# Performance work log

Measured on AMD Instinct MI355X. Metric: run time of the kernel, lower is better.

The kernel has to match this reference:

```python
"""Hybrid bidirectional encoder trunk: 4 interleaved layers (HGRN2 -> 2-D neighbourhood attention -> MLA -> HGRN2).

Each layer: x += 0.5*SwiGLU(RMSNorm(x)); x += Mixer_(i mod 3)(RMSNorm(x)); x += 0.5*SwiGLU(RMSNorm(x)).
Input x: (BATCH, SEQ, D_MODEL) float32. Output: (BATCH, SEQ, D_MODEL).
"""
import jax, jax.numpy as jnp
from jax import lax
import numpy as np

D_MODEL = 1024
BATCH = 8
SEQ = 4096
DEPTH = 4

N_MIXERS = 3
GRID_W = 64
D_FF = 2816
NORM_EPS = 1e-6
HG_HEADS = 8
HG_DK = D_MODEL // HG_HEADS
HG_DV = D_MODEL // HG_HEADS
HG_CHUNK = 16
NA_HEADS = 16
NA_HEAD_DIM = D_MODEL // NA_HEADS
NA_WIN_R = 8
NA_WIN_C = 16
MLA_HEADS = 16
MLA_Q_LORA = 768
MLA_KV_LORA = 256
MLA_NOPE = 64
MLA_ROPE = 32
MLA_V = 64
ROPE_THETA = 10000.0
Q_BLOCK = 128
N_A = (DEPTH + 2) // 3
N_B = (DEPTH + 1) // 3
N_C = DEPTH // 3
NEG_INF = -1e30


def _rms_norm(x, g):
    xf = x.astype(jnp.float32)
    y = xf * lax.rsqrt(jnp.mean(xf * xf, axis=-1, keepdims=True) + NORM_EPS)
    return (y * g.astype(jnp.float32)).astype(x.dtype)


def _swiglu(x, w_gu, w_down):
    g, u = jnp.split(x @ w_gu, 2, axis=-1)
    return (jax.nn.silu(g) * u) @ w_down


def _rope(x, pos):
    half = x.shape[-1] // 2
    inv_freq = ROPE_THETA ** (-jnp.arange(half, dtype=jnp.float32) / half)
    ang = pos.astype(jnp.float32)[:, None] * inv_freq[None, :]
    cos = jnp.cos(ang)[:, None, :]
    sin = jnp.sin(ang)[:, None, :]
    xf = x.astype(jnp.float32)
    x1, x2 = xf[..., :half], xf[..., half:]
    return jnp.concatenate([x1 * cos - x2 * sin, x2 * cos + x1 * sin], axis=-1).astype(x.dtype)


def _gla_chunk_scan(q, k, v, logf):
    H, T, dk = q.shape
    dv = v.shape[-1]
    n = T // HG_CHUNK
    q = q.reshape(H, n, HG_CHUNK, dk)
    k = k.reshape(H, n, HG_CHUNK, dk)
    v = v.reshape(H, n, HG_CHUNK, dv)
    b = jnp.cumsum(logf.reshape(H, n, HG_CHUNK, dk), axis=2)
    tri = np.tril(np.ones((HG_CHUNK, HG_CHUNK), dtype=bool))[:, :, None]
    diff = b[:, :, :, None, :] - b[:, :, None, :, :]
    decay = jnp.where(tri, jnp.exp(jnp.where(tri, diff, 0.0)), 0.0)
    attn = jnp.einsum('hntd,hntsd,hnsd->hnts', q, decay, k)
    o_intra = jnp.einsum('hnts,hnsv->hntv', attn, v)
    b_last = b[:, :, -1, :]
    q_inter = q * jnp.exp(b)
    k_inter = k * jnp.exp(b_last[:, :, None, :] - b)
    chunk_kv = jnp.einsum('hncd,hncv->hndv', k_inter, v)

    def step(state, inp):
        q_c, dl, kv_c = inp
        o_c = jnp.einsum('hcd,hdv->hcv', q_c, state)
        state = jnp.exp(dl)[..., None] * state + kv_c
        return state, o_c

    s0 = jnp.zeros((H, dk, dv), q.dtype)
    _, o_inter = lax.scan(step, s0, (q_inter.transpose(1, 0, 2, 3), b_last.transpose(1, 0, 2), chunk_kv.transpose(1, 0, 2, 3)))
    o = o_intra + o_inter.transpose(1, 0, 2, 3)
    return o.reshape(H, T, dv)


def _hgrn2_mixer(h, w_in, g_norm, w_out, lb):
    B, T, _ = h.shape
    q, zf, zb, i, g = jnp.split(h @ w_in, 5, axis=-1)

    def to_heads(t, d):
        return t.reshape(B, T, HG_HEADS, d).transpose(0, 2, 1, 3).astype(jnp.float32)

    lbh = lb.astype(jnp.float32).reshape(HG_HEADS, 1, HG_DK)
    log_lb = jnp.log(lbh)
    log_1m_lb = jnp.log1p(-lbh)

    def forget(z):
        logf = jnp.logaddexp(log_lb, log_1m_lb + jax.nn.log_sigmoid(to_heads(z, HG_DK)))
        return 1.0 - jnp.exp(logf), logf

    k_f, logf_f = forget(zf)
    k_b, logf_b = forget(zb)
    qh = to_heads(q, HG_DK) * (HG_DK ** -0.5)
    vh = to_heads(i, HG_DV)

    def per_seq(a):
        q_s, kf_s, lf_s, kb_s, lbw_s, v_s = a
        fwd = _gla_chunk_scan(q_s, kf_s, v_s, lf_s)
        bwd = _gla_chunk_scan(q_s[:, ::-1], kb_s[:, ::-1], v_s[:, ::-1], lbw_s[:, ::-1])[:, ::-1]
        return fwd + bwd

    o = lax.map(per_seq, (qh, k_f, logf_f, k_b, logf_b, vh))
    o = o.transpose(0, 2, 1, 3)
    gh = g.reshape(B, T, HG_HEADS, HG_DV).astype(jnp.float32)
    o = _rms_norm(o, g_norm) * jax.nn.silu(gh)
    return o.reshape(B, T, D_MODEL).astype(h.dtype) @ w_out


def _na_mixer(h, w_in, q_norm, k_norm, rpb, w_out):
    B, T, _ = h.shape
    rows = T // GRID_W
    win_r = min(NA_WIN_R, rows)
    q, k, v = jnp.split(h @ w_in, 3, axis=-1)
    shp = (B, rows, GRID_W, NA_HEADS, NA_HEAD_DIM)
    q = _rms_norm(q.reshape(shp), q_norm)
    k = _rms_norm(k.reshape(shp), k_norm)
    v = v.reshape(shp)
    cols = np.arange(GRID_W)
    col_start = np.clip(cols - NA_WIN_C // 2, 0, GRID_W - NA_WIN_C)
    col_mask = (cols[None, :] >= col_start[:, None]) & (cols[None, :] < col_start[:, None] + NA_WIN_C)
    col_off = np.clip(cols[None, :] - cols[:, None] + NA_WIN_C - 1, 0, 2 * NA_WIN_C - 2)
    rpb_cols = rpb.astype(jnp.float32)[:, :, col_off]
    scale = NA_HEAD_DIM ** -0.5

    def attend_row(r):
        r0 = jnp.clip(r - win_r // 2, 0, rows - win_r)
        q_r = lax.dynamic_index_in_dim(q, r, axis=1, keepdims=False)
        k_blk = lax.dynamic_slice_in_dim(k, r0, win_r, axis=1)
        v_blk = lax.dynamic_slice_in_dim(v, r0, win_r, axis=1)
        s = jnp.einsum('bqhd,brkhd->bhqrk', q_r, k_blk).astype(jnp.float32) * scale
        row_off = r0 + jnp.arange(win_r) - r + NA_WIN_R - 1
        bias = jnp.take(rpb_cols, row_off, axis=1).transpose(0, 2, 1, 3)
        s = jnp.where(col_mask[:, None, :], s + bias, NEG_INF)
        p = jax.nn.softmax(s.reshape(B, NA_HEADS, GRID_W, win_r * GRID_W), axis=-1)
        p = p.reshape(B, NA_HEADS, GRID_W, win_r, GRID_W).astype(v.dtype)
        return jnp.einsum('bhqrk,brkhd->bqhd', p, v_blk)

    o = lax.map(attend_row, jnp.arange(rows))
    o = o.transpose(1, 0, 2, 3, 4).reshape(B, T, D_MODEL)
    return o @ w_out


def _dense_attention_blocks(q, k, v):
    B, T, H, dqk = q.shape
    n_blk = T // Q_BLOCK
    scale = dqk ** -0.5
    q_blocks = q.reshape(B, n_blk, Q_BLOCK, H, dqk).transpose(1, 0, 2, 3, 4)

    def attend(q_b):
        s = jnp.einsum('bqhd,bkhd->bhqk', q_b, k).astype(jnp.float32) * scale
        p = jax.nn.softmax(s, axis=-1).astype(v.dtype)
        return jnp.einsum('bhqk,bkhd->bqhd', p, v)

    o = lax.map(attend, q_blocks)
    return o.transpose(1, 0, 2, 3, 4).reshape(B, T, H * v.shape[-1])


def _mla_mixer(h, w_in, q_a_norm, w_uq, kv_a_norm, w_ukv, q_norm, k_norm, w_out):
    B, T, _ = h.shape
    c = h @ w_in
    c_q = c[..., :MLA_Q_LORA]
    c_kv = c[..., MLA_Q_LORA:MLA_Q_LORA + MLA_KV_LORA]
    k_rope = c[..., MLA_Q_LORA + MLA_KV_LORA:]
    q = (_rms_norm(c_q, q_a_norm) @ w_uq).reshape(B, T, MLA_HEADS, MLA_NOPE + MLA_ROPE)
    kv = (_rms_norm(c_kv, kv_a_norm) @ w_ukv).reshape(B, T, MLA_HEADS, MLA_NOPE + MLA_V)
    k_rope = jnp.broadcast_to(k_rope[:, :, None, :], (B, T, MLA_HEADS, MLA_ROPE))
    k = jnp.concatenate([kv[..., :MLA_NOPE], k_rope], axis=-1)
    v = kv[..., MLA_NOPE:]
    q = _rms_norm(q, q_norm)
    k = _rms_norm(k, k_norm)
    pos = jnp.arange(T)
    q = jnp.concatenate([q[..., :MLA_NOPE], _rope(q[..., MLA_NOPE:], pos)], axis=-1)
    k = jnp.concatenate([k[..., :MLA_NOPE], _rope(k[..., MLA_NOPE:], pos)], axis=-1)
    return _dense_attention_blocks(q, k, v) @ w_out


def setup_inputs(seed: int = 0) -> dict:
    key = jax.random.key(seed)
    ks = iter(jax.random.split(key, 32))

    def nrm(shape, scale):
        return jax.random.normal(next(ks), shape, jnp.float32) * scale

    def gain(shape):
        return 1.0 + nrm(shape, 0.02)

    D = D_MODEL
    qk_dim = MLA_NOPE + MLA_ROPE
    return {
        'x': nrm((BATCH, SEQ, D), 1.0),
        'ffn1_norm': gain((DEPTH, D)),
        'ffn1_w_gu': nrm((DEPTH, D, 2 * D_FF), D ** -0.5),
        'ffn1_w_down': nrm((DEPTH, D_FF, D), D_FF ** -0.5),
        'mix_norm': gain((DEPTH, D)),
        'ffn2_norm': gain((DEPTH, D)),
        'ffn2_w_gu': nrm((DEPTH, D, 2 * D_FF), D ** -0.5),
        'ffn2_w_down': nrm((DEPTH, D_FF, D), D_FF ** -0.5),
        'hg_lb_logits': nrm((DEPTH, HG_HEADS * HG_DK), 0.5),
        'hg_w_in': nrm((N_A, D, 5 * D), D ** -0.5),
        'hg_g_norm': gain((N_A, HG_DV)),
        'hg_w_out': nrm((N_A, D, D), D ** -0.5),
        'na_w_in': nrm((N_B, D, 3 * D), D ** -0.5),
        'na_q_norm': gain((N_B, NA_HEAD_DIM)),
        'na_k_norm': gain((N_B, NA_HEAD_DIM)),
        'na_rpb': nrm((N_B, NA_HEADS, 2 * NA_WIN_R - 1, 2 * NA_WIN_C - 1), 0.2),
        'na_w_out': nrm((N_B, D, D), D ** -0.5),
        'mla_w_in': nrm((N_C, D, MLA_Q_LORA + MLA_KV_LORA + MLA_ROPE), D ** -0.5),
        'mla_q_a_norm': gain((N_C, MLA_Q_LORA)),
        'mla_w_uq': nrm((N_C, MLA_Q_LORA, MLA_HEADS * qk_dim), MLA_Q_LORA ** -0.5),
        'mla_kv_a_norm': gain((N_C, MLA_KV_LORA)),
        'mla_w_ukv': nrm((N_C, MLA_KV_LORA, MLA_HEADS * (MLA_NOPE + MLA_V)), MLA_KV_LORA ** -0.5),
        'mla_q_norm': gain((N_C, qk_dim)),
        'mla_k_norm': gain((N_C, qk_dim)),
        'mla_w_out': nrm((N_C, MLA_HEADS * MLA_V, D), (MLA_HEADS * MLA_V) ** -0.5),
    }


def reference(x, ffn1_norm, ffn1_w_gu, ffn1_w_down, mix_norm, ffn2_norm, ffn2_w_gu, ffn2_w_down,
              hg_lb_logits, hg_w_in, hg_g_norm, hg_w_out,
              na_w_in, na_q_norm, na_k_norm, na_rpb, na_w_out,
              mla_w_in, mla_q_a_norm, mla_w_uq, mla_kv_a_norm, mla_w_ukv, mla_q_norm, mla_k_norm, mla_w_out):
    gam = jnp.cumsum(jax.nn.softmax(hg_lb_logits.astype(jnp.float32), axis=0), axis=0)
    lb_all = gam - gam[0:1]
    ia = ib = ic = 0
    for layer in range(DEPTH):
        x = x + 0.5 * _swiglu(_rms_norm(x, ffn1_norm[layer]), ffn1_w_gu[layer], ffn1_w_down[layer])
        h = _rms_norm(x, mix_norm[layer])
        kind = layer % N_MIXERS
        if kind == 0:
            y = _hgrn2_mixer(h, hg_w_in[ia], hg_g_norm[ia], hg_w_out[ia], lb_all[layer])
            ia += 1
        elif kind == 1:
            y = _na_mixer(h, na_w_in[ib], na_q_norm[ib], na_k_norm[ib], na_rpb[ib], na_w_out[ib])
            ib += 1
        else:
            y = _mla_mixer(h, mla_w_in[ic], mla_q_a_norm[ic], mla_w_uq[ic], mla_kv_a_norm[ic], mla_w_ukv[ic],
                           mla_q_norm[ic], mla_k_norm[ic], mla_w_out[ic])
            ic += 1
        x = x + y
        x = x + 0.5 * _swiglu(_rms_norm(x, ffn2_norm[layer]), ffn2_w_gu[layer], ffn2_w_down[layer])
    return x
```

## Files before the change

kernel.hip:

```cpp
#include <hip/hip_runtime.h>
#include <hip/hip_cooperative_groups.h>
#include <cstdio>
#include <cstdint>
namespace cg = cooperative_groups;

#ifndef MULTI_LAUNCH
#define MULTI_LAUNCH 0
#endif

typedef unsigned short u16;
typedef unsigned int u32;
using bf16x8 = __attribute__((ext_vector_type(8))) short;
using bf16x4 = __attribute__((ext_vector_type(4))) short;
using f32x4 = __attribute__((ext_vector_type(4))) float;
using u32x2 = __attribute__((ext_vector_type(2))) unsigned int;
using u32x4 = __attribute__((ext_vector_type(4))) unsigned int;

#define DI __device__ __forceinline__
#define MFMA32(a, b, c) __builtin_amdgcn_mfma_f32_16x16x32_bf16((a), (b), (c), 0, 0, 0)

constexpr int MTOK = 32768;
constexpr float EPS = 1e-6f;
constexpr float LOG2E = 1.4426950408889634f;

// ... 239 lines not shown
#pragma unroll
          for (int j = 0; j < G_MT; ++j) acc[i][j] = zero4();
        ck = 0; ++cj;
      }
    }
#undef G_ISSUE
  }
  __syncthreads();
}

struct EpiSwiglu {
  u16* act;
  DI void operator()(f32x4 (&acc)[4][G_MT], int mb, int nb, int fr, int fq) const {
#pragma unroll
    for (int mt = 0; mt < G_MT; ++mt) {
      const int m = mb + mt * 16 + fr;
#pragma unroll
      for (int np = 0; np < 2; ++np) {
        const f32x4 g = acc[2 * np][mt], u = acc[2 * np + 1][mt];
        f32x4 r;
#pragma unroll
        for (int j = 0; j < 4; ++j) r[j] = siluf_(g[j]) * u[j];
        const int jc = (nb >> 1) + np * 16 + fq * 4;
        *(u32x2*)(act + (size_t)m * 2816 + jc) = pack4(r);
      }
    }
  }
};

struct EpiResid {
  float* X; float scale;
  DI void operator()(f32x4 (&acc)[4][G_MT], int mb, int nb, int fr, int fq) const {
#pragma unroll
    for (int mt = 0; mt < G_MT; ++mt) {
      const int m = mb + mt * 16 + fr;
#pragma unroll
      for (int nt = 0; nt < 4; ++nt) {
        f32x4* ptr = (f32x4*)(X + (size_t)m * 1024 + nb + nt * 16 + fq * 4);
        f32x4 v = *ptr;
        v += acc[nt][mt] * scale;
        *ptr = v;
      }
    }
  }
};

struct EpiStore {
  u16* out; int ldo; int nmax;
  DI void operator()(f32x4 (&acc)[4][G_MT], int mb, int nb, int fr, int fq) const {
#pragma unroll
    for (int mt = 0; mt < G_MT; ++mt) {
      const int m = mb + mt * 16 + fr;
#pragma unroll
      for (int nt = 0; nt < 4; ++nt) {
        const int n = nb + nt * 16 + fq * 4;
        if (n < nmax) *(u32x2*)(out + (size_t)m * ldo + n) = pack4(acc[nt][mt]);
      }
    }
  }
};

struct EpiHgIn {
  u16 *Q, *LFf, *LFb, *V, *G; const float* lb;
  DI void operator()(f32x4 (&acc)[4][G_MT], int mb, int nb, int fr, int fq) const {
    const int seg = nb >> 10, c0 = nb & 1023;
    u16* dst = seg == 0 ? Q : seg == 1 ? LFf : seg == 2 ? LFb : seg == 3 ? V : G;
#pragma unroll
    for (int mt = 0; mt < G_MT; ++mt) {
      const int m = mb + mt * 16 + fr;
#pragma unroll
      for (int nt = 0; nt < 4; ++nt) {
        const int c = c0 + nt * 16 + fq * 4;
        f32x4 a = acc[nt][mt], r;
        if (seg == 0) r = a * 0.08838834764831845f;
        else if (seg == 3) r = a;
        else if (seg == 4) {
#pragma unroll
          for (int j = 0; j < 4; ++j) r[j] = siluf_(a[j]);
        } else {
          const f32x4 l4 = *(const f32x4*)(lb + c);
#pragma unroll
          for (int j = 0; j < 4; ++j) {
            float z = fminf(fmaxf(a[j], -30.f), 30.f);
            float f = l4[j] + (1.f - l4[j]) * sigmoidf_(z);
            r[j] = __logf(f);
          }
        }
        *(u32x2*)(dst + (size_t)m * 1024 + c) = pack4(r);
      }
    }
  }
};

struct EpiNaIn {
  u16 *Q, *K, *VT; const float *qn, *kn;
  DI void operator()(f32x4 (&acc)[4][G_MT], int mb, int nb, int fr, int fq) const {
    const int seg = nb >> 10, h = (nb & 1023) >> 6;
    if (seg < 2) {
      u16* dst = seg == 0 ? Q : K;
      const float* gn = seg == 0 ? qn : kn;
      const float sc = seg == 0 ? 0.125f * LOG2E : 1.f;
#pragma unroll
      for (int mt = 0; mt < G_MT; ++mt) {
        const int m = mb + mt * 16 + fr;
        float ss = 0.f;
#pragma unroll
        for (int nt = 0; nt < 4; ++nt)
#pragma unroll
          for (int j = 0; j < 4; ++j) ss += acc[nt][mt][j] * acc[nt][mt][j];
        ss += __shfl_xor(ss, 16); ss += __shfl_xor(ss, 32);
        const float rstd = rsqrtf(ss * (1.f / 64.f) + EPS) * sc;
#pragma unroll
        for (int nt = 0; nt < 4; ++nt) {
          const int d = nt * 16 + fq * 4;
          const f32x4 g4 = *(const f32x4*)(gn + d);
          f32x4 r = acc[nt][mt] * rstd * g4;
          *(u32x2*)(dst + (size_t)m * 1024 + h * 64 + d) = pack4(r);
        }
      }
    } else {
#pragma unroll
      for (int mt = 0; mt < G_MT; ++mt) {
        const int m = mb + mt * 16 + fr;
        const int b = m >> 12, t = m & 4095;
#pragma unroll
        for (int nt = 0; nt < 4; ++nt)
#pragma unroll
          for (int j = 0; j < 4; ++j) {
            const int d = nt * 16 + fq * 4 + j;
            VT[((size_t)((b * 16 + h) * 64 + d)) * 4096 + t] = (u16)f2bf(acc[nt][mt][j]);
          }
      }
    }
  }
};

struct HgBufs {
  u16 *Q, *LFf, *LFb, *V, *G, *QIf, *QIb, *KITf, *KITb, *VTc, *OI, *OF, *OB, *Y;
  float *DECf, *DECb;
};

DI void hg_prep_phase(const HgBufs& hb, char* smem) {
  u32x4 rq, rf, rb, rv;
  {
    const int item0 = blockIdx.x, tid0 = otid();
    if (item0 < 8192) {
      const size_t g0 = ((size_t)(item0 >> 11) * 4096 + ((item0 >> 3) & 255) * 16 + (tid0 >> 4)) * 1024 + (item0 & 7) * 128 + (tid0 & 15) * 8;
      rq = *(const u32x4*)(hb.Q + g0); rf = *(const u32x4*)(hb.LFf + g0); rb = *(const u32x4*)(hb.LFb + g0); rv = *(const u32x4*)(hb.V + g0);
    }
  }
  for (int item = blockIdx.x; item < 8192; item += gridDim.x) {
  const int h = item & 7, n = (item >> 3) & 255, b = item >> 11;
  float* sq = (float*)smem; float* sbf = sq + 2112; float* sbb = sbf + 2112; float* skf = sbb + 2112;
  float* skb = skf + 2112; float* sv = skb + 2112; float* sA = sv + 2112;
  const int tid = otid();
  const int row = tid >> 4, c8 = (tid & 15) * 8;
  const size_t tok0 = (size_t)b * 4096 + n * 16;
  const size_t gidx = (tok0 + row) * 1024 + h * 128 + c8;
  {
#pragma unroll
    for (int e = 0; e < 8; ++e) {
      const int o = row * 132 + c8 + e;
      const float lf = bfget(rf, e), lb_ = bfget(rb, e);
      sq[o] = bfget(rq, e); sbf[o] = lf; sbb[o] = lb_;
      skf[o] = 1.f - __expf(lf); skb[o] = 1.f - __expf(lb_); sv[o] = bfget(rv, e);
    }
  }
  {
    const int nx = item + gridDim.x;
    if (nx < 8192) {
      const size_t g1 = ((size_t)(nx >> 11) * 4096 + ((nx >> 3) & 255) * 16 + row) * 1024 + (nx & 7) * 128 + c8;
      rq = *(const u32x4*)(hb.Q + g1); rf = *(const u32x4*)(hb.LFf + g1); rb = *(const u32x4*)(hb.LFb + g1); rv = *(const u32x4*)(hb.V + g1);
    }
  }
  __syncthreads();
  if (tid < 128) {
    const int d = tid; float a = 0.f;
#pragma unroll
    for (int t = 0; t < 16; ++t) { a += sbf[t * 132 + d]; sbf[t * 132 + d] = a; }
    hb.DECf[((size_t)b * 256 + n) * 1024 + h * 128 + d] = __expf(a);
  } else {
    const int d = tid - 128; float a = 0.f;
#pragma unroll
    for (int t = 15; t >= 0; --t) { a += sbb[t * 132 + d]; sbb[t * 132 + d] = a; }
    hb.DECb[((size_t)b * 256 + n) * 1024 + h * 128 + d] = __expf(a);
  }
  __syncthreads();
  {
    u32x4 of, ob;
#pragma unroll
    for (int e2 = 0; e2 < 4; ++e2) {
      const int o = row * 132 + c8 + 2 * e2;
      const float q0 = sq[o], q1 = sq[o + 1];
      of[e2] = pack2(q0 * __expf(sbf[o]), q1 * __expf(sbf[o + 1]));
      ob[e2] = pack2(q0 * __expf(sbb[o]), q1 * __expf(sbb[o + 1]));
    }
    *(u32x4*)(hb.QIf + gidx) = of; *(u32x4*)(hb.QIb + gidx) = ob;
  }
  {
    const int d = tid >> 1, t8 = (tid & 1) * 8;
    const float blf = sbf[15 * 132 + d], blb = sbb[d];
    u32x4 kf, kb, vv;
#pragma unroll
    for (int e2 = 0; e2 < 4; ++e2) {
      const int o0 = (t8 + 2 * e2) * 132 + d, o1 = o0 + 132;
      kf[e2] = pack2(skf[o0] * __expf(blf - sbf[o0]), skf[o1] * __expf(blf - sbf[o1]));
      kb[e2] = pack2(skb[o0] * __expf(blb - sbb[o0]), skb[o1] * __expf(blb - sbb[o1]));
      vv[e2] = pack2(sv[o0], sv[o1]);
    }
    const size_t cidx = (((size_t)(b * 8 + h) * 256 + n) * 128 + d) * 16 + t8;
    *(u32x4*)(hb.KITf + cidx) = kf; *(u32x4*)(hb.KITb + cidx) = kb; *(u32x4*)(hb.VTc + cidx) = vv;
  }
  {
    const int s = tid >> 4, dg = tid & 15, d0 = dg * 8, sw0 = (tid >> 6) * 4;
    float w[8];
    {
      const f32x4 a = *(const f32x4*)(skf + s * 132 + d0), b2 = *(const f32x4*)(skf + s * 132 + d0 + 4);
#pragma unroll
      for (int e = 0; e < 4; ++e) { w[e] = a[e]; w[4 + e] = b2[e]; }
    }
    float pdiag = 0.f;
    for (int t = sw0; t < 16; ++t) {
      if (t > s) {
        const f32x4 a = *(const f32x4*)(skf + t * 132 + d0), b2 = *(const f32x4*)(skf + t * 132 + d0 + 4);
#pragma unroll
        for (int e = 0; e < 4; ++e) { w[e] *= (1.f - a[e]); w[4 + e] *= (1.f - b2[e]); }
      }
      const f32x4 q0 = *(const f32x4*)(sq + t * 132 + d0), q1 = *(const f32x4*)(sq + t * 132 + d0 + 4);
      float part = 0.f;
#pragma unroll
      for (int e = 0; e < 4; ++e) part += q0[e] * w[e] + q1[e] * w[4 + e];
      part += __shfl_xor(part, 1); part += __shfl_xor(part, 2); part += __shfl_xor(part, 4); part += __shfl_xor(part, 8);
      if (t == s) pdiag = part;
      else if (t > s && dg == 0) sA[t * 17 + s] = part;
    }
    {
      const f32x4 a = *(const f32x4*)(skb + s * 132 + d0), b2 = *(const f32x4*)(skb + s * 132 + d0 + 4);
#pragma unroll
      for (int e = 0; e < 4; ++e) { w[e] = a[e]; w[4 + e] = b2[e]; }
    }
    for (int t = sw0 + 3; t >= 0; --t) {
      if (t < s) {
        const f32x4 a = *(const f32x4*)(skb + t * 132 + d0), b2 = *(const f32x4*)(skb + t * 132 + d0 + 4);
#pragma unroll
        for (int e = 0; e < 4; ++e) { w[e] *= (1.f - a[e]); w[4 + e] *= (1.f - b2[e]); }
      }
      const f32x4 q0 = *(const f32x4*)(sq + t * 132 + d0), q1 = *(const f32x4*)(sq + t * 132 + d0 + 4);
      float part = 0.f;
#pragma unroll
      for (int e = 0; e < 4; ++e) part += q0[e] * w[e] + q1[e] * w[4 + e];
      part += __shfl_xor(part, 1); part += __shfl_xor(part, 2); part += __shfl_xor(part, 4); part += __shfl_xor(part, 8);
      if (dg == 0) { if (t == s) sA[s * 17 + s] = pdiag + part; else if (t < s) sA[t * 17 + s] = part; }
    }
  }
  __syncthreads();
  {
    float o[8];
#pragma unroll
    for (int e = 0; e < 8; ++e) o[e] = 0.f;
#pragma unroll
    for (int s = 0; s < 16; ++s) {
      const float a = sA[row * 17 + s];
      const f32x4 v0 = *(const f32x4*)(sv + s * 132 + c8), v1 = *(const f32x4*)(sv + s * 132 + c8 + 4);
#pragma unroll
      for (int e = 0; e < 4; ++e) { o[e] += a * v0[e]; o[4 + e] += a * v1[e]; }
    }
    u32x4 r; r[0] = pack2(o[0], o[1]); r[1] = pack2(o[2], o[3]); r[2] = pack2(o[4], o[5]); r[3] = pack2(o[6], o[7]);
    *(u32x4*)(hb.OI + gidx) = r;
  }
  __syncthreads();
  }
}

constexpr int SC_NS = 6, SC_STAGE = 12288;
DI void scan_issue(char* smem, int slot, const u16* QI, const u16* KIT, const u16* VTc, const float* DEC, int b, int h, int vg, int n, int tid) {
  char* st = smem + slot * SC_STAGE + tid * 16;
  const size_t tok0 = (size_t)b * 4096 + n * 16;
  const int row = tid >> 4, lc = (tid & 15) ^ row;
  GLDS16(QI + (tok0 + row) * 1024 + h * 128 + lc * 8, st);
  const size_t cb = ((size_t)(b * 8 + h) * 256 + n) * 2048;
  GLDS16(KIT + cb + tid * 8, st + 4096);
  const float* dp = DEC + ((size_t)b * 256 + n) * 1024 + h * 128;
  const void* g3 = tid < 128 ? (const void*)(VTc + cb + vg * 1024 + tid * 8) : (const void*)(dp + ((tid - 128) & 31) * 4);
  GLDS16(g3, st + 8192);
}

DI void hg_scan_phase(const HgBufs& hb, char* smem) {
  const int tid = otid(), lane = tid & 63, wid = tid >> 6, fr = lane & 15, fq = lane >> 4;
  for (int item = blockIdx.x; item < 128; item += gridDim.x) {
    const int vg = item & 1, dir = (item >> 1) & 1, h = (item >> 2) & 7, b = item >> 5;
    const u16* QI = dir ? hb.QIb : hb.QIf; const u16* KIT = dir ? hb.KITb : hb.KITf;
    const float* DEC = dir ? hb.DECb : hb.DECf; u16* Oout = dir ? hb.OB : hb.OF;
    const int vs = vg * 4 + wid;
    f32x4 S[8];
#pragma unroll
    for (int i = 0; i < 8; ++i) S[i] = zero4();
#pragma unroll
    for (int s = 0; s < SC_NS - 1; ++s) scan_issue(smem, s, QI, KIT, hb.VTc, DEC, b, h, vg, dir ? 255 - s : s, tid);
    int slot = 0;
    for (int step = 0; step < 256; ++step) {
      if (step < SC_NS - 1) asm volatile("s_waitcnt vmcnt(12)" ::: "memory");
      else asm volatile("s_waitcnt vmcnt(32)" ::: "memory");
      __builtin_amdgcn_s_barrier();
      asm volatile("" ::: "memory");
      {
        const int ns = min(step + SC_NS - 1, 255);
        int islot = slot + SC_NS - 1; if (islot >= SC_NS) islot -= SC_NS;
        scan_issue(smem, islot, QI, KIT, hb.VTc, DEC, b, h, vg, dir ? 255 - ns : ns, tid);
      }
      const int n = dir ? 255 - step : step;
      const char* st = smem + slot * SC_STAGE;
      bf16x8 qa[4], ka[8]; f32x4 dc[8];
#pragma unroll
      for (int ks = 0; ks < 4; ++ks) {
        const int l0 = 4 * ks + (fq >> 1), l1 = l0 + 2;
        const bf16x4 lo = *(const bf16x4*)(st + fr * 256 + ((l0 ^ fr) * 16) + (fq & 1) * 8);
        const bf16x4 hi = *(const bf16x4*)(st + fr * 256 + ((l1 ^ fr) * 16) + (fq & 1) * 8);
        qa[ks] = cat4(lo, hi);
      }
      bf16x8 vb = *(const bf16x8*)(st + 8192 + (wid * 16 + fr) * 32 + (fq & 1) * 16);
#pragma unroll
      for (int dt = 0; dt < 8; ++dt) {
        ka[dt] = *(const bf16x8*)(st + 4096 + (dt * 16 + fr) * 32 + (fq & 1) * 16);
        dc[dt] = *(const f32x4*)(st + 8192 + 2048 + (dt * 16 + fq * 4) * 4);
      }
      asm volatile("s_waitcnt lgkmcnt(0)" ::: "memory");
      __builtin_amdgcn_sched_barrier(0);
      const bf16x8 z8 = {0, 0, 0, 0, 0, 0, 0, 0};
      if (fq >= 2) vb = z8;
      f32x4 o0 = zero4(), o1 = zero4();
      o0 = MFMA32(qa[0], pack8(S[0], S[1]), o0);
      o1 = MFMA32(qa[1], pack8(S[2], S[3]), o1);
      o0 = MFMA32(qa[2], pack8(S[4], S[5]), o0);
      o1 = MFMA32(qa[3], pack8(S[6], S[7]), o1);
#pragma unroll
      for (int dt = 0; dt < 8; ++dt) {
        if (fq >= 2) ka[dt] = z8;
        S[dt] = S[dt] * dc[dt];
        S[dt] = MFMA32(ka[dt], vb, S[dt]);
      }
      {
        const f32x4 o = o0 + o1;
        const size_t tok0 = (size_t)b * 4096 + n * 16;
        u16* op = Oout + (tok0 + fq * 4) * 1024 + h * 128 + vs * 16 + fr;
        const u32 w0 = pack2(o[0], o[1]), w1 = pack2(o[2], o[3]);
        asm volatile("global_store_short %0, %1, off" :: "v"(op), "v"(w0) : "memory");
        asm volatile("global_store_short_d16_hi %0, %1, off" :: "v"(op + 1024), "v"(w0) : "memory");
        asm volatile("global_store_short %0, %1, off" :: "v"(op + 2048), "v"(w1) : "memory");
        asm volatile("global_store_short_d16_hi %0, %1, off" :: "v"(op + 3072), "v"(w1) : "memory");
      }
      if (++slot == SC_NS) slot = 0;
    }
    asm volatile("s_waitcnt vmcnt(0)" ::: "memory");
    __syncthreads();
  }
}

DI void hg_combine_phase(const HgBufs& hb, const float* __restrict__ gnorm, int rows) {
  const int lane = otid() & 63, wid = otid() >> 6;
  const int h = lane >> 3, c16 = (lane & 7) * 16;
  const int stride = gridDim.x * 4;
  f32x4 gn[4];
#pragma unroll
  for (int i = 0; i < 4; ++i) gn[i] = *(const f32x4*)(gnorm + c16 + i * 4);
  for (int row = blockIdx.x * 4 + wid; row < rows; row += stride * 2) {
    u32x4 ra[2][2], rf[2][2], rb[2][2], rg[2][2];
#pragma unroll
    for (int j = 0; j < 2; ++j) {
      const int rj = row + j * stride;
      if (rj < rows) {
        const size_t g = (size_t)rj * 1024 + h * 128 + c16;
#pragma unroll
        for (int half = 0; half < 2; ++half) {
          ra[j][half] = *(const u32x4*)(hb.OI + g + half * 8); rf[j][half] = *(const u32x4*)(hb.OF + g + half * 8);
          rb[j][half] = *(const u32x4*)(hb.OB + g + half * 8); rg[j][half] = *(const u32x4*)(hb.G + g + half * 8);
        }
      }
    }
#pragma unroll
    for (int j = 0; j < 2; ++j) {
      const int rj = row + j * stride;
      if (rj < rows) {
        const size_t g = (size_t)rj * 1024 + h * 128 + c16;
        float o[16]; float ss = 0.f;
#pragma unroll
        for (int half = 0; half < 2; ++half)
#pragma unroll
          for (int e = 0; e < 8; ++e) { float v = bfget(ra[j][half], e) + bfget(rf[j][half], e) + bfget(rb[j][half], e); o[half * 8 + e] = v; ss += v * v; }
        ss += __shfl_xor(ss, 1); ss += __shfl_xor(ss, 2); ss += __shfl_xor(ss, 4);
        const float rstd = rsqrtf(ss * (1.f / 128.f) + EPS);
#pragma unroll
        for (int half = 0; half < 2; ++half) {
          u32x4 r;
#pragma unroll
          for (int e2 = 0; e2 < 4; ++e2) {
            const int e = half * 8 + 2 * e2;
            r[e2] = pack2(o[e] * rstd * gn[e >> 2][e & 3] * bfget(rg[j][half], 2 * e2), o[e + 1] * rstd * gn[(e + 1) >> 2][(e + 1) & 3] * bfget(rg[j][half], 2 * e2 + 1));
          }
          *(u32x4*)(hb.Y + g + half * 8) = r;
        }
      }
    }
  }
}

DI void na_attn_item(const u16* __restrict__ Q, const u16* __restrict__ K, const u16* __restrict__ VT, const float* __restrict__ rpb, u16* __restrict__ O, int item, int fr, int fq) {
  const int qt = item & 3, h = (item >> 2) & 15, r = (item >> 6) & 63, b = item >> 12;
  const int r0 = min(max(r - 4, 0), 56);
  const int cw0 = qt == 0 ? 0 : qt == 1 ? 8 : qt == 2 ? 24 : 32;
  const size_t tokq = (size_t)b * 4096 + r * 64 + qt * 16 + fr;
  bf16x8 qf[2];
#pragma unroll
  for (int ks = 0; ks < 2; ++ks) qf[ks] = *(const bf16x8*)(Q + tokq * 1024 + h * 64 + ks * 32 + fq * 8);
  f32x4 s[8][2];
#pragma unroll
  for (int kr = 0; kr < 8; ++kr)
#pragma unroll
    for (int hf = 0; hf < 2; ++hf) {
      const size_t tokk = (size_t)b * 4096 + (r0 + kr) * 64 + cw0 + hf * 16 + fr;
      const bf16x8 k0 = *(const bf16x8*)(K + tokk * 1024 + h * 64 + fq * 8);
      const bf16x8 k1 = *(const bf16x8*)(K + tokk * 1024 + h * 64 + 32 + fq * 8);
      f32x4 a = MFMA32(k0, qf[0], zero4());
      s[kr][hf] = MFMA32(k1, qf[1], a);
    }
  const int qc = qt * 16 + fr;
  const int cs = min(max(qc - 8, 0), 48);
  float mx = -1e30f;
#pragma unroll
  for (int kr = 0; kr < 8; ++kr) {
    const float* rp = rpb + (h * 15 + (r0 + kr - r + 7)) * 31;
#pragma unroll
    for (int hf = 0; hf < 2; ++hf)
#pragma unroll
      for (int j = 0; j < 4; ++j) {
        const int kc = cw0 + hf * 16 + fq * 4 + j;
        const bool valid = (kc >= cs) && (kc < cs + 16);
        const int ci = min(max(kc - qc + 15, 0), 30);
        const float v = valid ? s[kr][hf][j] + rp[ci] * LOG2E : -1e30f;
        s[kr][hf][j] = v; mx = fmaxf(mx, v);
      }
  }
  mx = fmaxf(mx, __shfl_xor(mx, 16)); mx = fmaxf(mx, __shfl_xor(mx, 32));
  float l = 0.f;
#pragma unroll
  for (int kr = 0; kr < 8; ++kr)
#pragma unroll
    for (int hf = 0; hf < 2; ++hf)
#pragma unroll
      for (int j = 0; j < 4; ++j) { const float pv = __builtin_amdgcn_exp2f(s[kr][hf][j] - mx); s[kr][hf][j] = pv; l += pv; }
  l += __shfl_xor(l, 16); l += __shfl_xor(l, 32);
  f32x4 o[4];
#pragma unroll
  for (int dt = 0; dt < 4; ++dt) o[dt] = zero4();
#pragma unroll
  for (int kr = 0; kr < 8; ++kr) {
    const bf16x8 pp = pack8(s[kr][0], s[kr][1]);
#pragma unroll
    for (int dt = 0; dt < 4; ++dt) {
      const u16* vp = VT + ((size_t)((b * 16 + h) * 64 + dt * 16 + fr)) * 4096 + (r0 + kr) * 64 + cw0 + fq * 4;
      const bf16x8 vf = cat4(*(const bf16x4*)vp, *(const bf16x4*)(vp + 16));
      o[dt] = MFMA32(vf, pp, o[dt]);
    }
  }
  const float inv = 1.f / l;
#pragma unroll
  for (int dt = 0; dt < 4; ++dt) *(u32x2*)(O + tokq * 1024 + h * 64 + dt * 16 + fq * 4) = pack4(o[dt] * inv);
}

DI void mla_norm_phase(const u16* __restrict__ CRAW, const float* __restrict__ gq, const float* __restrict__ gkv, u16* __restrict__ CQN, u16* __restrict__ CKVN, float* __restrict__ KROPE) {
  const int lane = otid() & 63, wid = otid() >> 6;
  for (int row = blockIdx.x * 4 + wid; row < MTOK; row += gridDim.x * 4) {
    const u16* c = CRAW + (size_t)row * 1056;
    f32x4 v[3]; float ss = 0.f;
#pragma unroll
    for (int i = 0; i < 3; ++i) {
      const u32x2 w = *(const u32x2*)(c + i * 256 + lane * 4);
      v[i][0] = bflo(w[0]); v[i][1] = bfhi(w[0]); v[i][2] = bflo(w[1]); v[i][3] = bfhi(w[1]);
      ss += v[i][0] * v[i][0] + v[i][1] * v[i][1] + v[i][2] * v[i][2] + v[i][3] * v[i][3];
    }
    ss = wave_sum(ss);
    const float rq = rsqrtf(ss * (1.f / 768.f) + EPS);
#pragma unroll
    for (int i = 0; i < 3; ++i) {
      const f32x4 g4 = *(const f32x4*)(gq + i * 256 + lane * 4);
      *(u32x2*)(CQN + (size_t)row * 768 + i * 256 + lane * 4) = pack4(v[i] * rq * g4);
    }
    {
      const u32x2 w = *(const u32x2*)(c + 768 + lane * 4);
      f32x4 k; k[0] = bflo(w[0]); k[1] = bfhi(w[0]); k[2] = bflo(w[1]); k[3] = bfhi(w[1]);
      float s2 = wave_sum(k[0] * k[0] + k[1] * k[1] + k[2] * k[2] + k[3] * k[3]);
      const float rk = rsqrtf(s2 * (1.f / 256.f) + EPS);
      const f32x4 g4 = *(const f32x4*)(gkv + lane * 4);
      *(u32x2*)(CKVN + (size_t)row * 256 + lane * 4) = pack4(k * rk * g4);
    }
    if (lane < 8) {
      const u32x2 w = *(const u32x2*)(c + 1024 + lane * 4);
      f32x4 k; k[0] = bflo(w[0]); k[1] = bfhi(w[0]); k[2] = bflo(w[1]); k[3] = bfhi(w[1]);
      *(f32x4*)(KROPE + (size_t)row * 32 + lane * 4) = k;
    }
  }
}

DI void mla_prep_phase(u16* __restrict__ Q, const u16* __restrict__ KVRAW, const float* __restrict__ KROPE, u16* __restrict__ Kout,
                       const float* __restrict__ gq, const float* __restrict__ gk, const float* __restrict__ RC, const float* __restrict__ RS) {
  const int lane = otid() & 63, wid = otid() >> 6;
  const int h = lane >> 2, sub = lane & 3;
  const float QS = 0.10206207261596577f * LOG2E;
  for (int m = blockIdx.x * 4 + wid; m < MTOK; m += gridDim.x * 4) {
    const int t = m & 4095;
    const f32x4 cs = *(const f32x4*)(RC + t * 16 + sub * 4), sn = *(const f32x4*)(RS + t * 16 + sub * 4);
#pragma unroll
    for (int which = 0; which < 2; ++which) {
      float nope[16]; f32x4 ra, rb;
      u16* dstp = (which == 0 ? Q : Kout) + (size_t)m * 1536 + h * 96;
      const float* gn = which == 0 ? gq : gk;
      if (which == 0) {
        const u32x4 w0 = *(const u32x4*)(dstp + sub * 16), w1 = *(const u32x4*)(dstp + sub * 16 + 8);
#pragma unroll
        for (int e = 0; e < 8; ++e) { nope[e] = bfget(w0, e); nope[8 + e] = bfget(w1, e); }
        const u32x2 a2 = *(const u32x2*)(dstp + 64 + sub * 4), b2 = *(const u32x2*)(dstp + 80 + sub * 4);
        ra[0] = bflo(a2[0]); ra[1] = bfhi(a2[0]); ra[2] = bflo(a2[1]); ra[3] = bfhi(a2[1]);
        rb[0] = bflo(b2[0]); rb[1] = bfhi(b2[0]); rb[2] = bflo(b2[1]); rb[3] = bfhi(b2[1]);
      } else {
        const u16* kp = KVRAW + (size_t)m * 2048 + h * 128 + sub * 16;
        const u32x4 w0 = *(const u32x4*)kp, w1 = *(const u32x4*)(kp + 8);
#pragma unroll
        for (int e = 0; e < 8; ++e) { nope[e] = bfget(w0, e); nope[8 + e] = bfget(w1, e); }
        ra = *(const f32x4*)(KROPE + (size_t)m * 32 + sub * 4);
        rb = *(const f32x4*)(KROPE + (size_t)m * 32 + 16 + sub * 4);
      }
      float ss = 0.f;
#pragma unroll
      for (int e = 0; e < 16; ++e) ss += nope[e] * nope[e];
#pragma unroll
      for (int e = 0; e < 4; ++e) ss += ra[e] * ra[e] + rb[e] * rb[e];
      ss += __shfl_xor(ss, 1); ss += __shfl_xor(ss, 2);
      const float rstd = rsqrtf(ss * (1.f / 96.f) + EPS) * (which == 0 ? QS : 1.f);
      u32x4 o0, o1;
#pragma unroll
      for (int e2 = 0; e2 < 4; ++e2) {
        o0[e2] = pack2(nope[2 * e2] * rstd * gn[sub * 16 + 2 * e2], nope[2 * e2 + 1] * rstd * gn[sub * 16 + 2 * e2 + 1]);
        o1[e2] = pack2(nope[8 + 2 * e2] * rstd * gn[sub * 16 + 8 + 2 * e2], nope[9 + 2 * e2] * rstd * gn[sub * 16 + 9 + 2 * e2]);
      }
      f32x4 oa, ob;
#pragma unroll
      for (int e = 0; e < 4; ++e) {
        const float a = ra[e] * rstd * gn[64 + sub * 4 + e], bq = rb[e] * rstd * gn[80 + sub * 4 + e];
        oa[e] = a * cs[e] - bq * sn[e];
        ob[e] = bq * cs[e] + a * sn[e];
      }
      *(u32x4*)(dstp + sub * 16) = o0; *(u32x4*)(dstp + sub * 16 + 8) = o1;
      *(u32x2*)(dstp + 64 + sub * 4) = pack4(oa); *(u32x2*)(dstp + 80 + sub * 4) = pack4(ob);
    }
  }
}

DI void mla_vt_phase(const u16* __restrict__ KVRAW, u16* __restrict__ VT, char* smem) {
  u16* tile = (u16*)smem;
  const int tid = otid();
  for (int item = blockIdx.x; item < 8192; item += gridDim.x) {
    const int tt = item & 63, bh = item >> 6, b = bh >> 4, h = bh & 15;
    {
      const int row = tid >> 2, part = tid & 3;
      const u16* src = KVRAW + ((size_t)b * 4096 + tt * 64 + row) * 2048 + h * 128 + 64 + part * 16;
      const u32x4 w0 = *(const u32x4*)src, w1 = *(const u32x4*)(src + 8);
      u32* d32 = (u32*)(tile + row * 66 + part * 16);
#pragma unroll
      for (int e = 0; e < 4; ++e) { d32[e] = w0[e]; d32[4 + e] = w1[e]; }
    }
    __syncthreads();
    {
      const int d = tid >> 2, tp = (tid & 3) * 16;
      u32x4 o0, o1;
#pragma unroll
      for (int e2 = 0; e2 < 4; ++e2) {
        o0[e2] = (u32)tile[(tp + 2 * e2) * 66 + d] | ((u32)tile[(tp + 2 * e2 + 1) * 66 + d] << 16);
        o1[e2] = (u32)tile[(tp + 8 + 2 * e2) * 66 + d] | ((u32)tile[(tp + 9 + 2 * e2) * 66 + d] << 16);
      }
      u16* dst = VT + ((size_t)(bh * 64 + d)) * 4096 + tt * 64 + tp;
      *(u32x4*)dst = o0; *(u32x4*)(dst + 8) = o1;
    }
    __syncthreads();
  }
}

constexpr int FA_KROW = 208, FA_VROW = 144, FA_KT = 64 * FA_KROW, FA_BUF = FA_KT + 64 * FA_VROW;
DI void mla_attn_item(const u16* __restrict__ Q, const u16* __restrict__ Kb, const u16* __restrict__ VT, u16* __restrict__ O, int item, char* smem) {
  const int qb = item & 15, bh = item >> 4, b = bh >> 4, h = bh & 15;
  const int tid = otid(), lane = tid & 63, wid = tid >> 6, fr = lane & 15, fq = lane >> 4;
  bf16x8 qf[4][3];
#pragma unroll
  for (int qt = 0; qt < 4; ++qt) {
    const size_t tq = (size_t)b * 4096 + qb * 256 + wid * 64 + qt * 16 + fr;
#pragma unroll
    for (int ks = 0; ks < 3; ++ks) qf[qt][ks] = *(const bf16x8*)(Q + tq * 1536 + h * 96 + ks * 32 + fq * 8);
  }
  f32x4 o[4][4];
#pragma unroll
  for (int i = 0; i < 4; ++i)
#pragma unroll
    for (int j = 0; j < 4; ++j) o[i][j] = zero4();
  float mrun[4] = {-1e30f, -1e30f, -1e30f, -1e30f}, lrun[4] = {0.f, 0.f, 0.f, 0.f};
  const u16* kg[3]; int ks_off[3];
#pragma unroll
  for (int i = 0; i < 3; ++i) {
    const int c = tid + 256 * i, row = c / 12, kc = c % 12;
    kg[i] = Kb + ((size_t)b * 4096 + row) * 1536 + h * 96 + kc * 8;
    ks_off[i] = row * FA_KROW + kc * 16;
  }
  const u16* vg[2]; int vs_off[2];
#pragma unroll
  for (int i = 0; i < 2; ++i) {
    const int c = tid + 256 * i, d = c >> 3, kc = c & 7;
    vg[i] = VT + ((size_t)(bh * 64 + d)) * 4096 + kc * 8;
    vs_off[i] = FA_KT + d * FA_VROW + kc * 16;
  }
  u32x4 rk[3], rv[2];
#pragma unroll
  for (int i = 0; i < 3; ++i) rk[i] = *(const u32x4*)(kg[i]);
#pragma unroll
  for (int i = 0; i < 2; ++i) rv[i] = *(const u32x4*)(vg[i]);
#pragma unroll
  for (int i = 0; i < 3; ++i) *(u32x4*)(smem + ks_off[i]) = rk[i];
#pragma unroll
  for (int i = 0; i < 2; ++i) *(u32x4*)(smem + vs_off[i]) = rv[i];
  __syncthreads();
  for (int kt = 0; kt < 64; ++kt) {
    const int cur = (kt & 1) * FA_BUF, nxt = FA_BUF - cur;
    if (kt + 1 < 64) {
      const size_t key0 = (size_t)(kt + 1) * 64;
#pragma unroll
      for (int i = 0; i < 3; ++i) rk[i] = *(const u32x4*)(kg[i] + key0 * 1536);
#pragma unroll
      for (int i = 0; i < 2; ++i) rv[i] = *(const u32x4*)(vg[i] + key0);
    }
#pragma unroll
    for (int kh = 0; kh < 2; ++kh) {
      f32x4 s[2][4];
#pragma unroll
      for (int kl = 0; kl < 2; ++kl) {
#pragma unroll
        for (int qt = 0; qt < 4; ++qt) s[kl][qt] = zero4();
#pragma unroll
        for (int ks = 0; ks < 3; ++ks) {
          const bf16x8 kf = *(const bf16x8*)(smem + cur + ((kh * 2 + kl) * 16 + fr) * FA_KROW + ks * 64 + fq * 16);
#pragma unroll
          for (int qt = 0; qt < 4; ++qt) s[kl][qt] = MFMA32(kf, qf[qt][ks], s[kl][qt]);
        }
      }
      bf16x8 pp[4];
      {
        float lm[4]; bool need = false;
#pragma unroll
        for (int qt = 0; qt < 4; ++qt) {
          const float m0 = fmaxf(fmaxf(s[0][qt][0], s[0][qt][1]), fmaxf(s[0][qt][2], s[0][qt][3]));
          const float m1 = fmaxf(fmaxf(s[1][qt][0], s[1][qt][1]), fmaxf(s[1][qt][2], s[1][qt][3]));
          lm[qt] = fmaxf(m0, m1);
          need = need || (lm[qt] > mrun[qt] + 8.f);
        }
        if (__any(need)) {
#pragma unroll
          for (int qt = 0; qt < 4; ++qt) {
            float mx = lm[qt];
            mx = fmaxf(mx, __shfl_xor(mx, 16)); mx = fmaxf(mx, __shfl_xor(mx, 32));
            const float mnew = fmaxf(mrun[qt], mx);
            const float alpha = __builtin_amdgcn_exp2f(mrun[qt] - mnew);
            mrun[qt] = mnew;
            lrun[qt] *= alpha;
#pragma unroll
            for (int dt = 0; dt < 4; ++dt) o[dt][qt] = o[dt][qt] * alpha;
          }
        }
#pragma unroll
        for (int qt = 0; qt < 4; ++qt) {
          const float mr = mrun[qt];
          float ps = 0.f;
#pragma unroll
          for (int kl = 0; kl < 2; ++kl)
#pragma unroll
            for (int j = 0; j < 4; ++j) { const float pv = __builtin_amdgcn_exp2f(s[kl][qt][j] - mr); s[kl][qt][j] = pv; ps += pv; }
          lrun[qt] += ps;
          pp[qt] = pack8(s[0][qt], s[1][qt]);
        }
      }
#pragma unroll
      for (int dt = 0; dt < 4; ++dt) {
        const char* vp = smem + cur + FA_KT + (dt * 16 + fr) * FA_VROW + (kh * 32 + fq * 4) * 2;
        const bf16x8 vf = cat4(*(const bf16x4*)vp, *(const bf16x4*)(vp + 32));
#pragma unroll
        for (int qt = 0; qt < 4; ++qt) o[dt][qt] = MFMA32(vf, pp[qt], o[dt][qt]);
      }
    }
    if (kt + 1 < 64) {
#pragma unroll
      for (int i = 0; i < 3; ++i) *(u32x4*)(smem + nxt + ks_off[i]) = rk[i];
#pragma unroll
      for (int i = 0; i < 2; ++i) *(u32x4*)(smem + nxt + vs_off[i]) = rv[i];
    }
    __syncthreads();
  }
#pragma unroll
  for (int qt = 0; qt < 4; ++qt) {
    float l = lrun[qt];
    l += __shfl_xor(l, 16); l += __shfl_xor(l, 32);
    const float inv = 1.f / l;
    const size_t tq = (size_t)b * 4096 + qb * 256 + wid * 64 + qt * 16 + fr;
#pragma unroll
    for (int dt = 0; dt < 4; ++dt) *(u32x2*)(O + tq * 1024 + h * 64 + dt * 16 + fq * 4) = pack4(o[dt][qt] * inv);
  }
}

#define XB_TMO      128
#define XB_XCNT(j)  (256  + 64 * (j))
#define XB_XSUB(j)  (1280 + 64 * (j))
#define XB_XGEN(j)  (2304 + 64 * (j))
#define XB_TOP      3328
#define XB_TOPGEN   3392
#define XCD_BAR_WORDS 3456
#define XB_SPIN_CAP (1u << 22)
DI unsigned xb_ld(unsigned* p) { return __hip_atomic_load(p, __ATOMIC_RELAXED, __HIP_MEMORY_SCOPE_AGENT); }
DI unsigned xb_add(unsigned* p, unsigned v) { return __hip_atomic_fetch_add(p, v, __ATOMIC_RELAXED, __HIP_MEMORY_SCOPE_AGENT); }
DI unsigned xb_xcc_id() { return (unsigned)__builtin_amdgcn_s_getreg((3 << 11) | 20) & 0xFu; }
#define XB_SPIN(cond, bar) do { unsigned _sp = 0; while (cond) { __builtin_amdgcn_s_sleep(1); \
    if ((++_sp & 255u) == 0u) { if (xb_ld(&(bar)[XB_TMO])) break; if (_sp > XB_SPIN_CAP) { atomicAdd(&(bar)[XB_TMO], 1u); break; } } } } while (0)

DI void xcd_barrier_complete(unsigned* bar, unsigned x, unsigned& nloc, unsigned& nx) {
  const unsigned G = gridDim.x;
  unsigned sum, cnt, mine, sp = 0u;
  for (;;) {
    sum = 0u; cnt = 0u; mine = 0u;
#pragma unroll
    for (unsigned j = 0; j < 16; ++j) { const unsigned c = xb_ld(&bar[XB_XCNT(j)]); sum += c; cnt += (c > 0u) ? 1u : 0u; mine = (j == x) ? c : mine; }
    if (sum == G) break;
    __builtin_amdgcn_s_sleep(1);
    if ((++sp & 255u) == 0u) { if (xb_ld(&bar[XB_TMO])) break; if (sp > XB_SPIN_CAP) { atomicAdd(&bar[XB_TMO], 1u); break; } }
  }
  nloc = mine > 0u ? mine : 1u; nx = cnt > 0u ? cnt : 1u;
}

DI void xcd_barrier(unsigned* bar, volatile unsigned* st) {
  asm volatile("s_waitcnt vmcnt(0)" ::: "memory");
  __syncthreads();
  if (threadIdx.x == 0) {
    __builtin_amdgcn_s_waitcnt(0);
    const unsigned x = xb_xcc_id();
    unsigned nloc = st[0], nx = st[1];
    if (nloc == 0u) { xcd_barrier_complete(bar, x, nloc, nx); st[0] = nloc; st[1] = nx; }
    const unsigned old = xb_add(&bar[XB_XSUB(x)], 1u);
    const unsigned gen = old / nloc;
    if (old + 1u == (gen + 1u) * nloc) {
      __builtin_amdgcn_fence(__ATOMIC_RELEASE, "agent");
      asm volatile("s_waitcnt vmcnt(0)" ::: "memory");
      const unsigned og = xb_add(&bar[XB_TOP], 1u);
      const unsigned tg = og / nx;
      if (og + 1u == (tg + 1u) * nx) xb_add(&bar[XB_TOPGEN], 1u);
      else XB_SPIN(xb_ld(&bar[XB_TOPGEN]) == tg, bar);
      __builtin_amdgcn_fence(__ATOMIC_ACQUIRE, "agent");
      xb_add(&bar[XB_XGEN(x)], 1u);
      asm volatile("s_waitcnt vmcnt(0)" ::: "memory");
    } else {
      XB_SPIN(xb_ld(&bar[XB_XGEN(x)]) == gen, bar);
      __builtin_amdgcn_fence(__ATOMIC_ACQUIRE, "agent");
      asm volatile("s_waitcnt vmcnt(0)" ::: "memory");
    }
  }
  __syncthreads();
}

#ifndef ENMASK
#define ENMASK 0xffffffffu
#endif
#define EN(i) ((ENMASK >> (i)) & 1u)
#ifndef DUPMASK
#define DUPMASK 0u
#endif
#define DUP(i) ((DUPMASK >> (i)) & 1u)
#ifndef BAR2
#define BAR2 0
// ... 153 lines not shown
```

Before: 11.72 ms.

## Software-pipeline HGRN2 scan LDS reads and replace shuffle reductions with LDS partials

The HGRN2 scan loop now double-buffers its MFMA operand registers, reading the next chunk's Q/K/V fragments from LDS while the current chunk's MFMAs run. Wait counts are adjusted to match. The intra-chunk prep phase stores per-lane partial dot products to a new LDS scratch area and reduces them in a separate pass, replacing four cross-lane shuffles per step. The MLA attention path gets empty asm uses that pin the Q fragments in registers before the key loop. The costs are higher register pressure from the two operand sets, extra LDS footprint, and one more barrier in prep.

```diff
diff --git a/kernel.hip b/kernel.hip
--- a/kernel.hip
+++ b/kernel.hip
@@ -415,7 +415,7 @@
   for (int item = blockIdx.x; item < 8192; item += gridDim.x) {
   const int h = item & 7, n = (item >> 3) & 255, b = item >> 11;
   float* sq = (float*)smem; float* sbf = sq + 2112; float* sbb = sbf + 2112; float* skf = sbb + 2112;
-  float* skb = skf + 2112; float* sv = skb + 2112; float* sA = sv + 2112;
+  float* skb = skf + 2112; float* sv = skb + 2112; float* sP = sv + 2112; float* sA = sP + 5120;
   const int tid = otid();
   const int row = tid >> 4, c8 = (tid & 15) * 8;
   const size_t tok0 = (size_t)b * 4096 + n * 16;
@@ -493,9 +493,8 @@
       float part = 0.f;
 #pragma unroll
       for (int e = 0; e < 4; ++e) part += q0[e] * w[e] + q1[e] * w[4 + e];
-      part += __shfl_xor(part, 1); part += __shfl_xor(part, 2); part += __shfl_xor(part, 4); part += __shfl_xor(part, 8);
       if (t == s) pdiag = part;
-      else if (t > s && dg == 0) sA[t * 17 + s] = part;
+      else if (t > s) sP[(t * 16 + s) * 20 + dg] = part;
     }
     {
       const f32x4 a = *(const f32x4*)(skb + s * 132 + d0), b2 = *(const f32x4*)(skb + s * 132 + d0 + 4);
@@ -512,9 +511,17 @@
       float part = 0.f;
 #pragma unroll
       for (int e = 0; e < 4; ++e) part += q0[e] * w[e] + q1[e] * w[4 + e];
-      part += __shfl_xor(part, 1); part += __shfl_xor(part, 2); part += __shfl_xor(part, 4); part += __shfl_xor(part, 8);
-      if (dg == 0) { if (t == s) sA[s * 17 + s] = pdiag + part; else if (t < s) sA[t * 17 + s] = part; }
-    }
+      if (t == s) sP[(s * 16 + s) * 20 + dg] = pdiag + part;
+      else if (t < s) sP[(t * 16 + s) * 20 + dg] = part;
+    }
+  }
+  __syncthreads();
+  {
+    const int t = tid >> 4, s = tid & 15;
+    const float* pp = sP + (t * 16 + s) * 20;
+    const f32x4 p0 = *(const f32x4*)pp, p1 = *(const f32x4*)(pp + 4), p2 = *(const f32x4*)(pp + 8), p3 = *(const f32x4*)(pp + 12);
+    const f32x4 ps = (p0 + p1) + (p2 + p3);
+    sA[t * 17 + s] = (ps[0] + ps[1]) + (ps[2] + ps[3]);
   }
   __syncthreads();
   {
@@ -548,6 +555,43 @@
   GLDS16(g3, st + 8192);
 }
 
+struct ScanRegs { bf16x8 qa[4]; bf16x8 ka[8]; bf16x8 vb; };
+
+DI void scan_read(ScanRegs& r, const char* st, int wid, int fr, int fq) {
+#pragma unroll
+  for (int ks = 0; ks < 4; ++ks) {
+    const int l0 = 4 * ks + (fq >> 1), l1 = l0 + 2;
+    const bf16x4 lo = *(const bf16x4*)(st + fr * 256 + ((l0 ^ fr) * 16) + (fq & 1) * 8);
+    const bf16x4 hi = *(const bf16x4*)(st + fr * 256 + ((l1 ^ fr) * 16) + (fq & 1) * 8);
+    r.qa[ks] = cat4(lo, hi);
+  }
+  r.vb = *(const bf16x8*)(st + 8192 + (wid * 16 + fr) * 32 + (fq & 1) * 16);
+#pragma unroll
+  for (int dt = 0; dt < 8; ++dt) r.ka[dt] = *(const bf16x8*)(st + 4096 + (dt * 16 + fr) * 32 + (fq & 1) * 16);
+}
+
+DI void scan_compute(f32x4 (&S)[8], ScanRegs& r, const f32x4 (&dc)[8], u16* op, int fq) {
+  const bf16x8 z8 = {0, 0, 0, 0, 0, 0, 0, 0};
+  if (fq >= 2) r.vb = z8;
+  f32x4 o0 = zero4(), o1 = zero4();
+  o0 = MFMA32(r.qa[0], pack8(S[0], S[1]), o0);
+  o1 = MFMA32(r.qa[1], pack8(S[2], S[3]), o1);
+  o0 = MFMA32(r.qa[2], pack8(S[4], S[5]), o0);
+  o1 = MFMA32(r.qa[3], pack8(S[6], S[7]), o1);
+#pragma unroll
+  for (int dt = 0; dt < 8; ++dt) {
+    if (fq >= 2) r.ka[dt] = z8;
+    S[dt] = S[dt] * dc[dt];
+    S[dt] = MFMA32(r.ka[dt], r.vb, S[dt]);
+  }
+  const f32x4 o = o0 + o1;
+  const u32 w0 = pack2(o[0], o[1]), w1 = pack2(o[2], o[3]);
+  asm volatile("global_store_short %0, %1, off" :: "v"(op), "v"(w0) : "memory");
+  asm volatile("global_store_short_d16_hi %0, %1, off" :: "v"(op + 1024), "v"(w0) : "memory");
+  asm volatile("global_store_short %0, %1, off" :: "v"(op + 2048), "v"(w1) : "memory");
+  asm volatile("global_store_short_d16_hi %0, %1, off" :: "v"(op + 3072), "v"(w1) : "memory");
+}
+
 DI void hg_scan_phase(const HgBufs& hb, char* smem) {
   const int tid = otid(), lane = tid & 63, wid = tid >> 6, fr = lane & 15, fq = lane >> 4;
   for (int item = blockIdx.x; item < 128; item += gridDim.x) {
@@ -555,65 +599,40 @@
     const u16* QI = dir ? hb.QIb : hb.QIf; const u16* KIT = dir ? hb.KITb : hb.KITf;
     const float* DEC = dir ? hb.DECb : hb.DECf; u16* Oout = dir ? hb.OB : hb.OF;
     const int vs = vg * 4 + wid;
+    u16* obase = Oout + ((size_t)b * 4096 + fq * 4) * 1024 + h * 128 + vs * 16 + fr;
     f32x4 S[8];
 #pragma unroll
     for (int i = 0; i < 8; ++i) S[i] = zero4();
 #pragma unroll
     for (int s = 0; s < SC_NS - 1; ++s) scan_issue(smem, s, QI, KIT, hb.VTc, DEC, b, h, vg, dir ? 255 - s : s, tid);
+    asm volatile("s_waitcnt vmcnt(12)" ::: "memory");
+    __builtin_amdgcn_s_barrier();
+    asm volatile("" ::: "memory");
+    ScanRegs ra, rb;
+    scan_read(ra, smem, wid, fr, fq);
     int slot = 0;
-    for (int step = 0; step < 256; ++step) {
-      if (step < SC_NS - 1) asm volatile("s_waitcnt vmcnt(12)" ::: "memory");
-      else asm volatile("s_waitcnt vmcnt(32)" ::: "memory");
-      __builtin_amdgcn_s_barrier();
-      asm volatile("" ::: "memory");
-      {
-        const int ns = min(step + SC_NS - 1, 255);
-        int islot = slot + SC_NS - 1; if (islot >= SC_NS) islot -= SC_NS;
-        scan_issue(smem, islot, QI, KIT, hb.VTc, DEC, b, h, vg, dir ? 255 - ns : ns, tid);
-      }
-      const int n = dir ? 255 - step : step;
-      const char* st = smem + slot * SC_STAGE;
-      bf16x8 qa[4], ka[8]; f32x4 dc[8];
-#pragma unroll
-      for (int ks = 0; ks < 4; ++ks) {
-        const int l0 = 4 * ks + (fq >> 1), l1 = l0 + 2;
-        const bf16x4 lo = *(const bf16x4*)(st + fr * 256 + ((l0 ^ fr) * 16) + (fq & 1) * 8);
-        const bf16x4 hi = *(const bf16x4*)(st + fr * 256 + ((l1 ^ fr) * 16) + (fq & 1) * 8);
-        qa[ks] = cat4(lo, hi);
-      }
-      bf16x8 vb = *(const bf16x8*)(st + 8192 + (wid * 16 + fr) * 32 + (fq & 1) * 16);
-#pragma unroll
-      for (int dt = 0; dt < 8; ++dt) {
-        ka[dt] = *(const bf16x8*)(st + 4096 + (dt * 16 + fr) * 32 + (fq & 1) * 16);
-        dc[dt] = *(const f32x4*)(st + 8192 + 2048 + (dt * 16 + fq * 4) * 4);
-      }
-      asm volatile("s_waitcnt lgkmcnt(0)" ::: "memory");
-      __builtin_amdgcn_sched_barrier(0);
-      const bf16x8 z8 = {0, 0, 0, 0, 0, 0, 0, 0};
-      if (fq >= 2) vb = z8;
-      f32x4 o0 = zero4(), o1 = zero4();
-      o0 = MFMA32(qa[0], pack8(S[0], S[1]), o0);
-      o1 = MFMA32(qa[1], pack8(S[2], S[3]), o1);
-      o0 = MFMA32(qa[2], pack8(S[4], S[5]), o0);
-      o1 = MFMA32(qa[3], pack8(S[6], S[7]), o1);
-#pragma unroll
-      for (int dt = 0; dt < 8; ++dt) {
-        if (fq >= 2) ka[dt] = z8;
-        S[dt] = S[dt] * dc[dt];
-        S[dt] = MFMA32(ka[dt], vb, S[dt]);
-      }
-      {
-        const f32x4 o = o0 + o1;
-        const size_t tok0 = (size_t)b * 4096 + n * 16;
-        u16* op = Oout + (tok0 + fq * 4) * 1024 + h * 128 + vs * 16 + fr;
-        const u32 w0 = pack2(o[0], o[1]), w1 = pack2(o[2], o[3]);
-        asm volatile("global_store_short %0, %1, off" :: "v"(op), "v"(w0) : "memory");
-        asm volatile("global_store_short_d16_hi %0, %1, off" :: "v"(op + 1024), "v"(w0) : "memory");
-        asm volatile("global_store_short %0, %1, off" :: "v"(op + 2048), "v"(w1) : "memory");
-        asm volatile("global_store_short_d16_hi %0, %1, off" :: "v"(op + 3072), "v"(w1) : "memory");
-      }
-      if (++slot == SC_NS) slot = 0;
-    }
+#define SCAN_STEP(STEP, CUR, NXT) do { \
+      const int step_ = (STEP); \
+      if (step_ < 4) asm volatile("s_waitcnt vmcnt(9) lgkmcnt(0)" ::: "memory"); \
+      else asm volatile("s_waitcnt vmcnt(25) lgkmcnt(0)" ::: "memory"); \
+      __builtin_amdgcn_s_barrier(); \
+      asm volatile("" ::: "memory"); \
+      { const int ns_ = min(step_ + SC_NS - 1, 255); \
+        int is_ = slot + SC_NS - 1; if (is_ >= SC_NS) is_ -= SC_NS; \
+        scan_issue(smem, is_, QI, KIT, hb.VTc, DEC, b, h, vg, dir ? 255 - ns_ : ns_, tid); } \
+      f32x4 dc_[8]; \
+      { const char* st_ = smem + slot * SC_STAGE + 8192 + 2048 + fq * 16; \
+        _Pragma("unroll") for (int dt = 0; dt < 8; ++dt) dc_[dt] = *(const f32x4*)(st_ + dt * 64); } \
+      int nslot_ = slot + 1; if (nslot_ == SC_NS) nslot_ = 0; \
+      if (step_ + 1 < 256) scan_read(NXT, smem + nslot_ * SC_STAGE, wid, fr, fq); \
+      { const int n_ = dir ? 255 - step_ : step_; \
+        scan_compute(S, CUR, dc_, obase + (size_t)n_ * 16 * 1024, fq); } \
+      slot = nslot_; } while (0)
+    for (int step = 0; step < 256; step += 2) {
+      SCAN_STEP(step, ra, rb);
+      SCAN_STEP(step + 1, rb, ra);
+    }
+#undef SCAN_STEP
     asm volatile("s_waitcnt vmcnt(0)" ::: "memory");
     __syncthreads();
   }
@@ -887,6 +906,10 @@
   for (int i = 0; i < 3; ++i) *(u32x4*)(smem + ks_off[i]) = rk[i];
 #pragma unroll
   for (int i = 0; i < 2; ++i) *(u32x4*)(smem + vs_off[i]) = rv[i];
+#pragma unroll
+  for (int qt = 0; qt < 4; ++qt)
+#pragma unroll
+    for (int ks = 0; ks < 3; ++ks) asm volatile("" :: "v"(qf[qt][ks]));
   __syncthreads();
   for (int kt = 0; kt < 64; ++kt) {
     const int cur = (kt & 1) * FA_BUF, nxt = FA_BUF - cur;
```

After: 11.55 ms. Within noise of the previous version (-1.5%).
